# Kernel optimization log

Hardware: AMD Instinct MI355X
Metric: run time of the kernel (lower is better)

Reference implementation:

```python
import math
import jax
import jax.numpy as jnp
from jax import lax

D_MODEL = 1024
BATCH = 8
SEQ = 4096
DEPTH = 4

GRID_W = 64
EPS = 1e-6

S5_WIDTH = D_MODEL // 2
S5_GROUP = 16
S5_GROUPS = S5_WIDTH // S5_GROUP
S5_STATE = 64
S5_MAX_RE = -1e-4

HEAD_DIM = 64
N_Q_HEADS = (D_MODEL // 2) // HEAD_DIM
N_KV_HEADS = 2
Q_PER_KV = N_Q_HEADS // N_KV_HEADS
ATTN_WIDTH = N_Q_HEADS * HEAD_DIM
KV_WIDTH = N_KV_HEADS * HEAD_DIM
ROPE_AXIS_DIM = HEAD_DIM // 2
ROPE_FREQS = ROPE_AXIS_DIM // 2
ROPE_BASE = 10000.0
Q_BLOCK = 128

HYB_IN = S5_WIDTH + ATTN_WIDTH + 2 * KV_WIDTH
HYB_OUT = S5_WIDTH + ATTN_WIDTH

LRU_WIDTH = D_MODEL
LRU_HEADS = 16
LRU_BLOCK = LRU_WIDTH // LRU_HEADS
CONV_WIDTH = 4
CONV_LEFT = 2
LRU_C = 8.0

D_FF = 4 * D_MODEL

N_EVEN = (DEPTH + 1) // 2
N_ODD = DEPTH // 2


def rms_norm(x, w):
    xf = x.astype(jnp.float32)
    y = xf * lax.rsqrt(jnp.mean(xf * xf, axis=-1, keepdims=True) + EPS)
    return (y * w.astype(jnp.float32)).astype(x.dtype)


def _linear_combine(e1, e2):
    a1, b1 = e1
    a2, b2 = e2
    return a1 * a2, a2 * b1 + b2


def _complex_linear_combine(e1, e2):
    ar1, ai1, br1, bi1 = e1
    ar2, ai2, br2, bi2 = e2
    return (ar1 * ar2 - ai1 * ai2,
            ar1 * ai2 + ai1 * ar2,
            ar2 * br1 - ai2 * bi1 + br2,
            ar2 * bi1 + ai2 * br1 + bi2)


def s5_mixer(u, lam_re, lam_im, log_dt, b_re, b_im, c_re, c_im, d, glu_w, glu_b):
    bsz, seq, _ = u.shape
    f32 = jnp.float32
    uf = u.astype(f32).reshape(bsz, seq, S5_GROUPS, S5_GROUP)
    y = uf * d.astype(f32).reshape(S5_GROUPS, S5_GROUP)
    for direction in range(2):
        lr = jnp.minimum(lam_re[direction].astype(f32), S5_MAX_RE)
        li = lam_im[direction].astype(f32)
        dt = jnp.exp(log_dt[direction].astype(f32))[:, None]
        mag = jnp.exp(lr * dt)
        abar_re = mag * jnp.cos(li * dt)
        abar_im = mag * jnp.sin(li * dt)
        den = lr * lr + li * li
        nr = abar_re - 1.0
        f_re = (nr * lr + abar_im * li) / den
        f_im = (abar_im * lr - nr * li) / den
        br = b_re[direction].astype(f32)
        bi = b_im[direction].astype(f32)
        bb_re = f_re[..., None] * br - f_im[..., None] * bi
        bb_im = f_re[..., None] * bi + f_im[..., None] * br
        bu_re = jnp.einsum("bsgc,gpc->bsgp", uf, bb_re)
        bu_im = jnp.einsum("bsgc,gpc->bsgp", uf, bb_im)
        a_shape = (1, seq, S5_GROUPS, S5_STATE)
        _, _, h_re, h_im = lax.associative_scan(
            _complex_linear_combine,
            (jnp.broadcast_to(abar_re, a_shape), jnp.broadcast_to(abar_im, a_shape), bu_re, bu_im),
            reverse=(direction == 1), axis=1)
        y = y + (jnp.einsum("bsgp,gcp->bsgc", h_re, c_re[direction].astype(f32))
                 - jnp.einsum("bsgp,gcp->bsgc", h_im, c_im[direction].astype(f32)))
    y = y.reshape(bsz, seq, S5_WIDTH)
    g = jax.nn.gelu(y)
    out = g * jax.nn.sigmoid(g @ glu_w.astype(f32) + glu_b.astype(f32))
    return out.astype(u.dtype)


def axial_rope_tables(seq):
    rows = seq // GRID_W
    row_idx = jnp.repeat(jnp.arange(rows, dtype=jnp.float32), GRID_W)
    col_idx = jnp.tile(jnp.arange(GRID_W, dtype=jnp.float32), rows)
    inv_freq = ROPE_BASE ** (-jnp.arange(ROPE_FREQS, dtype=jnp.float32) / ROPE_FREQS)
    ang = jnp.stack([row_idx[:, None] * inv_freq, col_idx[:, None] * inv_freq], axis=1)
    return jnp.cos(ang), jnp.sin(ang)


def apply_axial_rope(x, cos, sin):
    shp = x.shape
    xs = x.reshape(shp[0], shp[1], shp[2], 2, 2, ROPE_FREQS)
    x1, x2 = xs[..., 0, :], xs[..., 1, :]
    c = cos[None, :, None]
    s = sin[None, :, None]
    return jnp.stack([x1 * c - x2 * s, x2 * c + x1 * s], axis=-2).reshape(shp)


def axial_gqa(q, k, v, q_norm, k_norm, cos, sin):
    bsz, seq, _ = q.shape
    f32 = jnp.float32
    qf = rms_norm(q.astype(f32).reshape(bsz, seq, N_Q_HEADS, HEAD_DIM), q_norm)
    kf = rms_norm(k.astype(f32).reshape(bsz, seq, N_KV_HEADS, HEAD_DIM), k_norm)
    qf = apply_axial_rope(qf, cos, sin) * (HEAD_DIM ** -0.5)
    kf = apply_axial_rope(kf, cos, sin)
    vf = v.astype(f32).reshape(bsz, seq, N_KV_HEADS, HEAD_DIM)
    n_blk = seq // Q_BLOCK
    qb = qf.reshape(bsz, n_blk, Q_BLOCK, N_KV_HEADS, Q_PER_KV, HEAD_DIM).transpose(1, 0, 2, 3, 4, 5)

    def block(q_blk):
        s = jnp.einsum("bqkgd,bskd->bkgqs", q_blk, kf)
        p = jax.nn.softmax(s, axis=-1)
        return jnp.einsum("bkgqs,bskd->bqkgd", p, vf)

    o = lax.map(block, qb)
    o = o.transpose(1, 0, 2, 3, 4, 5).reshape(bsz, seq, ATTN_WIDTH)
    return o.astype(q.dtype)


def rglru_mixer(z, conv_w, conv_b, ra_w, ra_b, ix_w, ix_b, lam):
    bsz, seq, _ = z.shape
    f32 = jnp.float32
    zf = z.astype(f32)
    gate, xr = zf[..., :LRU_WIDTH], zf[..., LRU_WIDTH:]
    xc = lax.conv_general_dilated(
        xr, conv_w.astype(f32)[:, None, :], window_strides=(1,),
        padding=[(CONV_LEFT, CONV_WIDTH - 1 - CONV_LEFT)],
        dimension_numbers=("NWC", "WIO", "NWC"),
        feature_group_count=LRU_WIDTH) + conv_b.astype(f32)
    xb = xc.reshape(bsz, seq, LRU_HEADS, LRU_BLOCK)
    hs = []
    for direction in range(2):
        r = jax.nn.sigmoid(jnp.einsum("bshi,hij->bshj", xb, ra_w[direction].astype(f32)).reshape(bsz, seq, LRU_WIDTH)
                           + ra_b[direction].astype(f32))
        i = jax.nn.sigmoid(jnp.einsum("bshi,hij->bshj", xb, ix_w[direction].astype(f32)).reshape(bsz, seq, LRU_WIDTH)
                           + ix_b[direction].astype(f32))
        log_a = -LRU_C * r * jax.nn.softplus(-lam[direction].astype(f32))
        a = jnp.exp(log_a)
        b = jnp.sqrt(-jnp.expm1(2.0 * log_a)) * (i * xc)
        _, h = lax.associative_scan(_linear_combine, (a, b), reverse=(direction == 1), axis=1)
        hs.append(h)
    y = hs[0] + hs[1]
    return (y * jax.nn.gelu(gate)).astype(z.dtype)


def setup_inputs(seed: int = 0) -> dict:
    key = jax.random.key(seed)
    keys = iter(jax.random.split(key, 48))

    def normal(shape, std):
        return std * jax.random.normal(next(keys), shape, jnp.float32)

    def uniform(shape, lo, hi):
        return jax.random.uniform(next(keys), shape, jnp.float32, lo, hi)

    D = D_MODEL
    x = normal((BATCH, SEQ, D), 1.0)
    c = normal((BATCH, D), 1.0)
    norm_w = 1.0 + normal((DEPTH, 2, D), 0.02)
    ada_w = normal((DEPTH, D, 6 * D), 0.1 * D ** -0.5)
    gate_offset = jnp.tile(jnp.repeat(jnp.array([0.0, 0.0, 1.0], jnp.float32), D), 2)
    ada_b = normal((DEPTH, 6 * D), 0.02) + gate_offset
    mlp_w1 = normal((DEPTH, D, D_FF), D ** -0.5)
    mlp_w2 = normal((DEPTH, D_FF, D), D_FF ** -0.5)
    final_norm_w = 1.0 + normal((D,), 0.02)

    hyb_w_in = normal((N_EVEN, D, HYB_IN), D ** -0.5)
    s5_lam_re = -0.5 + normal((N_EVEN, 2, S5_GROUPS, S5_STATE), 0.01)
    s5_lam_im = jnp.pi * jnp.arange(S5_STATE, dtype=jnp.float32) + normal((N_EVEN, 2, S5_GROUPS, S5_STATE), 0.01)
    s5_log_dt = uniform((N_EVEN, 2, S5_GROUPS), math.log(1e-3), math.log(1e-1))
    s5_b_re = normal((N_EVEN, 2, S5_GROUPS, S5_STATE, S5_GROUP), (2 * S5_GROUP) ** -0.5)
    s5_b_im = normal((N_EVEN, 2, S5_GROUPS, S5_STATE, S5_GROUP), (2 * S5_GROUP) ** -0.5)
    s5_c_re = normal((N_EVEN, 2, S5_GROUPS, S5_GROUP, S5_STATE), S5_STATE ** -0.5)
    s5_c_im = normal((N_EVEN, 2, S5_GROUPS, S5_GROUP, S5_STATE), S5_STATE ** -0.5)
    s5_d = normal((N_EVEN, S5_WIDTH), 1.0)
    s5_glu_w = normal((N_EVEN, S5_WIDTH, S5_WIDTH), S5_WIDTH ** -0.5)
    s5_glu_b = normal((N_EVEN, S5_WIDTH), 0.01)
    attn_q_norm = 1.0 + normal((N_EVEN, HEAD_DIM), 0.02)
    attn_k_norm = 1.0 + normal((N_EVEN, HEAD_DIM), 0.02)
    hyb_w_out = normal((N_EVEN, HYB_OUT, D), HYB_OUT ** -0.5)

    rec_w_in = normal((N_ODD, D, 2 * LRU_WIDTH), D ** -0.5)
    rec_conv_w = normal((N_ODD, CONV_WIDTH, LRU_WIDTH), CONV_WIDTH ** -0.5)
    rec_conv_b = normal((N_ODD, LRU_WIDTH), 0.01)
    rec_ra_w = normal((N_ODD, 2, LRU_HEADS, LRU_BLOCK, LRU_BLOCK), LRU_BLOCK ** -0.5)
    rec_ra_b = normal((N_ODD, 2, LRU_WIDTH), 0.01)
    rec_ix_w = normal((N_ODD, 2, LRU_HEADS, LRU_BLOCK, LRU_BLOCK), LRU_BLOCK ** -0.5)
    rec_ix_b = normal((N_ODD, 2, LRU_WIDTH), 0.01)
    a_c = uniform((N_ODD, 2, LRU_WIDTH), 0.9, 0.999)
    s = a_c ** (1.0 / LRU_C)
    rec_lam = jnp.log(s) - jnp.log1p(-s)
    rec_w_out = normal((N_ODD, LRU_WIDTH, D), LRU_WIDTH ** -0.5)

    return {"x": x, "c": c, "norm_w": norm_w, "ada_w": ada_w, "ada_b": ada_b,
            "mlp_w1": mlp_w1, "mlp_w2": mlp_w2, "final_norm_w": final_norm_w,
            "hyb_w_in": hyb_w_in, "s5_lam_re": s5_lam_re, "s5_lam_im": s5_lam_im,
            "s5_log_dt": s5_log_dt, "s5_b_re": s5_b_re, "s5_b_im": s5_b_im,
            "s5_c_re": s5_c_re, "s5_c_im": s5_c_im, "s5_d": s5_d,
            "s5_glu_w": s5_glu_w, "s5_glu_b": s5_glu_b,
            "attn_q_norm": attn_q_norm, "attn_k_norm": attn_k_norm, "hyb_w_out": hyb_w_out,
            "rec_w_in": rec_w_in, "rec_conv_w": rec_conv_w, "rec_conv_b": rec_conv_b,
            "rec_ra_w": rec_ra_w, "rec_ra_b": rec_ra_b, "rec_ix_w": rec_ix_w,
            "rec_ix_b": rec_ix_b, "rec_lam": rec_lam, "rec_w_out": rec_w_out}


def reference(x, c, norm_w, ada_w, ada_b, mlp_w1, mlp_w2, final_norm_w,
              hyb_w_in, s5_lam_re, s5_lam_im, s5_log_dt, s5_b_re, s5_b_im,
              s5_c_re, s5_c_im, s5_d, s5_glu_w, s5_glu_b,
              attn_q_norm, attn_k_norm, hyb_w_out,
              rec_w_in, rec_conv_w, rec_conv_b, rec_ra_w, rec_ra_b, rec_ix_w,
              rec_ix_b, rec_lam, rec_w_out):
    seq = x.shape[1]
    cos, sin = axial_rope_tables(seq)
    c_act = jax.nn.silu(c)
    h = x
    for layer in range(DEPTH):
        mod = (c_act @ ada_w[layer] + ada_b[layer])[:, None, :]
        sh1, sc1, g1, sh2, sc2, g2 = jnp.split(mod, 6, axis=-1)
        u = rms_norm(h, norm_w[layer, 0]) * (1.0 + sc1) + sh1
        if layer % 2 == 0:
            e = layer // 2
            z = u @ hyb_w_in[e]
            z_s5 = z[..., :S5_WIDTH]
            z_q = z[..., S5_WIDTH:S5_WIDTH + ATTN_WIDTH]
            z_k = z[..., S5_WIDTH + ATTN_WIDTH:S5_WIDTH + ATTN_WIDTH + KV_WIDTH]
            z_v = z[..., S5_WIDTH + ATTN_WIDTH + KV_WIDTH:]
            y_s5 = s5_mixer(z_s5, s5_lam_re[e], s5_lam_im[e], s5_log_dt[e], s5_b_re[e], s5_b_im[e],
                            s5_c_re[e], s5_c_im[e], s5_d[e], s5_glu_w[e], s5_glu_b[e])
            y_att = axial_gqa(z_q, z_k, z_v, attn_q_norm[e], attn_k_norm[e], cos, sin)
            mix = jnp.concatenate([y_s5, y_att], axis=-1) @ hyb_w_out[e]
        else:
# ... rest of the reference not shown
```

## Files before the change

kernel.hip:

```cpp
#include <hip/hip_runtime.h>
#include <hip/hip_bf16.h>
#include <hip/hip_cooperative_groups.h>
#include <cstdio>
#include <cstdint>
#include <cmath>
namespace cg = cooperative_groups;
__device__ __forceinline__ int otid() { int t = threadIdx.x; asm volatile("" : "+v"(t)); return t; }
__device__ __forceinline__ float shx(float v, int mask, int lane) { return __builtin_bit_cast(float, __builtin_amdgcn_ds_bpermute((lane ^ mask) << 2, __builtin_bit_cast(int, v))); }
namespace pg8 {
#define PG8_LAS __attribute__((address_space(3)))
typedef unsigned short bf16_t;
typedef short bf16x8 __attribute__((ext_vector_type(8)));
typedef float f32x4 __attribute__((ext_vector_type(4)));
typedef unsigned u32x4 __attribute__((ext_vector_type(4)));
constexpr int BM = 256, BK = 64, HALF = 128, HTB = HALF * BK * 2  , STAGE_BYTES = 8 * HTB, NXCD = 8, WGM = 8;

__host__ __device__ __forceinline__ int lds_byte(int r, int c) { const int st = (r >> 4) * 2 + (c >> 5), rr = r & 15, cc = c & 31, ob = rr * 64 + cc * 2; return st * 1024 + (ob ^ (((ob >> 9) & 1) << 5)); }
__host__ __device__ __forceinline__ void stage_rc(int b, int& R, int& C) { const int st = b / 1024, sb = b % 1024, swz = sb ^ (((sb >> 9) & 1) << 5); R = (st >> 1) * 16 + swz / 64; C = (st & 1) * 32 + (swz % 64) / 2; }
__host__ __device__ __forceinline__ int perm32(int rho) { const int n = rho >> 4, i = rho & 15; return 8 * (i >> 2) + 4 * n + (i & 3); }

struct Unit { int pm, pn; };
typedef unsigned u32x2 __attribute__((ext_vector_type(2)));
}
namespace pg8 {
// ... 576 lines not shown
__device__ __forceinline__ void skinny_gemm(const LAS float* Al, LAS float* red, const float* W, int ldw, int col0, float* out, int ldo, const float* bias, int tid) {
    const int wave = tid >> 6, lane = tid & 63;
    float acc[8];
#pragma unroll
    for (int b = 0; b < 8; ++b) acc[b] = 0.f;
    const float* wp = W + (size_t)(128 * wave) * ldw + col0 + lane;
#pragma unroll 8
    for (int k = 0; k < 128; ++k) {
        const float w = wp[(size_t)k * ldw];
#pragma unroll
        for (int b = 0; b < 8; ++b) acc[b] += Al[b * 1024 + 128 * wave + k] * w;
    }
#pragma unroll
    for (int b = 0; b < 8; ++b) red[(wave * 8 + b) * 64 + lane] = acc[b];
    __syncthreads();
    { const int b = tid >> 6; float s = 0.f;
#pragma unroll
      for (int w = 0; w < 8; ++w) s += red[(w * 8 + b) * 64 + lane];
      out[(size_t)b * ldo + col0 + lane] = s + (bias ? bias[col0 + lane] : 0.f); }
    __syncthreads();
}

__device__ __forceinline__ void s5_tables(int e, int g, const float* lam_re, const float* lam_im, const float* log_dt, const float* b_re, const float* b_im, const float* c_re, const float* c_im,
                                          bf16_t* TT, bf16_t* PT, f32x2* A32, LAS unsigned char* lds, int tid) {
    LAS f32x2* PW = (LAS f32x2*)lds;
    LAS f32x2* BB = PW + 2 * 64 * 33;
    LAS f32x2* CC = BB + 2 * 64 * 16;
    LAS float* KF = (LAS float*)(CC + 2 * 16 * 64);
    if (tid < 128) {
        const int d = tid >> 6, p = tid & 63;
        const int li_ = ((e * 2 + d) * 32 + g) * 64 + p;
        const double lr = (double)fminf(lam_re[li_], -1e-4f), li = (double)lam_im[li_];
        const double dt = dexp_small((double)log_dt[(e * 2 + d) * 32 + g] * 0.25); const double dt4 = (dt * dt) * (dt * dt);
        double ar1 = 1.0, ai1 = 0.0;
        for (int tau = 0; tau <= 32; ++tau) {
            const double mag = dexp_small((double)tau * lr * dt4);
            double c, s; dcis((double)tau * li * dt4, c, s);
            PW[(d * 64 + p) * 33 + tau] = mk2((float)(mag * c), (float)(mag * s));
            if (tau == 1) { ar1 = mag * c; ai1 = mag * s; }
            if (tau == 32) A32[(g * 2 + d) * 64 + p] = mk2((float)(mag * c), (float)(mag * s));
        }
        const double den = lr * lr + li * li, nr = ar1 - 1.0;
        const double fre = (nr * lr + ai1 * li) / den, fim = (ai1 * lr - nr * li) / den;
        for (int c = 0; c < 16; ++c) { const double br = (double)b_re[(size_t)li_ * 16 + c], bi = (double)b_im[(size_t)li_ * 16 + c];
            BB[(d * 64 + p) * 16 + c] = mk2((float)(fre * br - fim * bi), (float)(fre * bi + fim * br)); }
    }
#pragma unroll
    for (int i = 0; i < 4; ++i) { const int idx = tid + 512 * i; const int d = idx >> 10, r = idx & 1023;
        const size_t src = (size_t)((e * 2 + d) * 32 + g) * 1024 + r; CC[idx] = mk2(c_re[src], c_im[src]); }
    __syncthreads();
    {   const int d = tid >> 8, c = (tid >> 4) & 15, cp = tid & 15;
        float kacc[32];
#pragma unroll
        for (int t = 0; t < 32; ++t) kacc[t] = 0.f;
        for (int p = 0; p < 64; ++p) {
            const f32x2 cc = CC[(d * 16 + c) * 64 + p], bb = BB[(d * 64 + p) * 16 + cp];
            const float cbr = cc.x * bb.x - cc.y * bb.y, cbi = cc.x * bb.y + cc.y * bb.x;
#pragma unroll
            for (int t = 0; t < 32; ++t) { const f32x2 pw = PW[(d * 64 + p) * 33 + t]; kacc[t] += cbr * pw.x - cbi * pw.y; }
        }
#pragma unroll
        for (int t = 0; t < 32; ++t) KF[(d * 32 + t) * 256 + c * 16 + cp] = kacc[t];
    }
    __syncthreads();
    for (int i = 0; i < 64; ++i) {
        const int idx = tid + 512 * i, n = idx >> 6, ch = idx & 63, sl = ch >> 1, cp0 = (ch & 1) * 8, tl = n >> 4, c = n & 15;
        float v[8];
#pragma unroll
        for (int j = 0; j < 8; ++j) { float x = 0.f; if (tl >= sl) x += KF[(tl - sl) * 256 + c * 16 + cp0 + j]; if (sl >= tl) x += KF[(32 + sl - tl) * 256 + c * 16 + cp0 + j]; v[j] = x; }
        v4u o; o.x = pk2(v[0], v[1]); o.y = pk2(v[2], v[3]); o.z = pk2(v[4], v[5]); o.w = pk2(v[6], v[7]);
        *(v4u*)(TT + ((size_t)(g * 512 + n) * 768 + sl * 16 + cp0)) = o;
    }
    for (int i = 0; i < 32; ++i) {
        const int idx = tid + 512 * i, n = idx >> 5, ch = idx & 31, col0 = ch * 8, q = col0 >> 6, p0 = col0 & 63, d = q >> 1, tl = n >> 4, c = n & 15;
        const int tau = d == 0 ? tl + 1 : 32 - tl;
        float v[8];
#pragma unroll
        for (int j = 0; j < 8; ++j) { const f32x2 cc = CC[(d * 16 + c) * 64 + p0 + j], pw = PW[(d * 64 + p0 + j) * 33 + tau];
            const float wr_ = cc.x * pw.x - cc.y * pw.y, wi_ = cc.x * pw.y + cc.y * pw.x; v[j] = (q & 1) ? -wi_ : wr_; }
        v4u o; o.x = pk2(v[0], v[1]); o.y = pk2(v[2], v[3]); o.z = pk2(v[4], v[5]); o.w = pk2(v[6], v[7]);
        *(v4u*)(TT + ((size_t)(g * 512 + n) * 768 + 512 + col0)) = o;
    }
    for (int i = 0; i < 32; ++i) {
        const int idx = tid + 512 * i, n = idx >> 6, ch = idx & 63, sl = ch >> 1, cp0 = (ch & 1) * 8, d = n >> 7, ri = (n >> 6) & 1, p = n & 63;
        const int tau = d == 0 ? 31 - sl : sl;
        const f32x2 pw = PW[(d * 64 + p) * 33 + tau];
        float v[8];
#pragma unroll
        for (int j = 0; j < 8; ++j) { const f32x2 bb = BB[(d * 64 + p) * 16 + cp0 + j]; v[j] = ri ? (pw.x * bb.y + pw.y * bb.x) : (pw.x * bb.x - pw.y * bb.y); }
        v4u o; o.x = pk2(v[0], v[1]); o.y = pk2(v[2], v[3]); o.z = pk2(v[4], v[5]); o.w = pk2(v[6], v[7]);
        *(v4u*)(PT + ((size_t)(g * 256 + n) * 512 + sl * 16 + cp0)) = o;
    }
    __syncthreads();
}

__device__ __forceinline__ void rope_table(f32x2* gtab, int tid) {
    for (int idx = tid; idx < 1024; idx += NTHR) { const int pos = idx >> 4, f = idx & 15;
        const float invf = __builtin_amdgcn_exp2f(-(float)f * (13.287712379549449f / 16.0f));
        double c, s; dcis((double)((float)pos * invf), c, s); gtab[idx] = mk2((float)c, (float)s); }
}
__device__ __forceinline__ void qkprep_phase(bf16_t* Q, bf16_t* Kb, const float* qn, const float* kn, const f32x2* gtab, LAS unsigned char* lds, int tid, int gw, int ngw) {
    LAS f32x2* tab = (LAS f32x2*)lds;
    for (int idx = tid; idx < 1024; idx += NTHR) tab[idx] = gtab[idx];
    __syncthreads();
    const int lane = tid & 63, j = lane & 7;
    const int axis = j >> 2, fb = (j & 1) * 8; const bool second = (j & 2) != 0;
    const float C2 = 0.125f * 1.4426950408889634f;
    for (int it = gw; it < MTOK + MTOK / 4; it += ngw) {
        bf16_t* ptr; const float* nwp; int tok; float scale;
        if (it < MTOK) { tok = it; ptr = Q + (size_t)tok * 512 + lane * 8; nwp = qn; scale = C2; }
        else { tok = (it - MTOK) * 4 + (lane >> 4); ptr = Kb + (size_t)tok * 128 + (lane & 15) * 8; nwp = kn; scale = 1.0f; }
        const int s = tok & 4095, pos = axis == 0 ? (s >> 6) : (s & 63);
        const v4u raw = *(const v4u*)ptr;
        float x[8] = {bflo(raw.x), bfhi(raw.x), bflo(raw.y), bfhi(raw.y), bflo(raw.z), bfhi(raw.z), bflo(raw.w), bfhi(raw.w)};
        float ss = 0.f;
#pragma unroll
        for (int i = 0; i < 8; ++i) ss += x[i] * x[i];
        ss += shx(ss, 1, lane); ss += shx(ss, 2, lane); ss += shx(ss, 4, lane);
        const float rs = 1.0f / sqrtf(ss * (1.0f / 64.0f) + 1e-6f);
        const f32x4 w0 = *(const f32x4*)(nwp + j * 8), w1 = *(const f32x4*)(nwp + j * 8 + 4);
        float y[8], o[8];
#pragma unroll
        for (int i = 0; i < 8; ++i) y[i] = x[i] * rs * (i < 4 ? w0[i] : w1[i - 4]);
#pragma unroll
        for (int i = 0; i < 8; ++i) { const float pr = shx(y[i], 2, lane); const f32x2 cs = tab[pos * 16 + fb + i];
            o[i] = (second ? (y[i] * cs.x + pr * cs.y) : (y[i] * cs.x - pr * cs.y)) * scale; }
        v4u w; w.x = cvt_pk_bf16(o[0], o[1]); w.y = cvt_pk_bf16(o[2], o[3]); w.z = cvt_pk_bf16(o[4], o[5]); w.w = cvt_pk_bf16(o[6], o[7]);
        *(v4u*)ptr = w;
    }
}

__device__ __forceinline__ void s5_scan_phase(const float* E, bf16_t* AP, const f32x2* A32, int tid, int bid, int G) {
    for (int it = bid; it < 256; it += G) {
        const int g = it & 31, b = it >> 5;
        if (tid < 128) {
            const int d = tid >> 6, p = tid & 63;
            const f32x2 a = A32[(g * 2 + d) * 64 + p];
            const float* Eb = E + (size_t)(g * 1024 + b * 128) * 256 + d * 128 + p;
            bf16_t* Hb = AP + (size_t)(g * 1024 + b * 128) * 768 + 512 + d * 128 + p;
            float hr = 0.f, hi = 0.f;
            for (int kk = 0; kk < 128; kk += 8) {
                float er[8], ei[8];
#pragma unroll
                for (int j = 0; j < 8; ++j) { const int k = d ? 127 - (kk + j) : kk + j; er[j] = Eb[(size_t)k * 256]; ei[j] = Eb[(size_t)k * 256 + 64]; }
#pragma unroll
                for (int j = 0; j < 8; ++j) { const int k = d ? 127 - (kk + j) : kk + j;
                    Hb[(size_t)k * 768] = (bf16_t)f2bf(hr); Hb[(size_t)k * 768 + 64] = (bf16_t)f2bf(hi);
                    const float nr = a.x * hr - a.y * hi + er[j], ni = a.x * hi + a.y * hr + ei[j]; hr = nr; hi = ni; }
            }
        }
    }
}

__device__ __forceinline__ void rglru_phase(int o, const bf16_t* Z, bf16_t* HF, bf16_t* MIX, const float* conv_w, const float* conv_b, const float* ra_w, const float* ra_b,
                                            const float* ix_w, const float* ix_b, const float* lam, LAS unsigned char* lds, int tid, int bid, int G) {
    LAS bf16_t* XA = (LAS bf16_t*)lds;
    LAS float* SA = (LAS float*)(lds + 36864);
    LAS float* SB = SA + 256 * 33;
    LAS float* SEGA = SB + 256 * 33;
    LAS float* SEGB = SEGA + 512;
    LAS float* CAR = SEGB + 512;
    const int wave = tid >> 6, lane = tid & 63, n32 = lane & 31, hi = lane >> 5;
    for (int unit = bid; unit < 256; unit += G) {
        const int b = unit >> 5, hd = (unit & 31) >> 1, hf = unit & 1;
        const int ic0 = 64 * hd, oc0 = ic0 + 32 * hf, cg = tid & 7;
        float cw[4][8], cb[8];
#pragma unroll
        for (int i = 0; i < 8; ++i) { cb[i] = conv_b[o * 1024 + ic0 + 8 * cg + i];
#pragma unroll
            for (int j = 0; j < 4; ++j) cw[j][i] = conv_w[(o * 4 + j) * 1024 + ic0 + 8 * cg + i]; }
#pragma unroll 1
        for (int dir = 0; dir < 2; ++dir) {
            bf16x8 BR[4], BI[4];
#pragma unroll
            for (int ks = 0; ks < 4; ++ks)
#pragma unroll
                for (int i = 0; i < 8; ++i) { const int k = 16 * ks + 8 * hi + i; const size_t off = ((size_t)((o * 2 + dir) * 16 + hd) * 64 + k) * 64 + 32 * hf + n32;
                    BR[ks][i] = (short)f2bf(ra_w[off]); BI[ks][i] = (short)f2bf(ix_w[off]); }
            const int och = oc0 + n32;
            const float rab = ra_b[(o * 2 + dir) * 1024 + och], ixb = ix_b[(o * 2 + dir) * 1024 + och];
            const float lm = lam[(o * 2 + dir) * 1024 + och];
            const float sp8 = 8.0f * (fmaxf(-lm, 0.f) + log1pf(__expf(-fabsf(lm))));
            if (tid < 32) CAR[tid] = 0.f;
            __syncthreads();
#pragma unroll 1
            for (int ci = 0; ci < 16; ++ci) {
                const int c = dir ? 15 - ci : ci, t0 = 256 * c;
#pragma unroll 1
                for (int i4 = 0; i4 < 4; ++i4) {
                    const int tt = (tid >> 3) + 64 * i4, t = t0 + tt;
                    float xc[8];
#pragma unroll
                    for (int i = 0; i < 8; ++i) xc[i] = cb[i];
#pragma unroll
                    for (int j = 0; j < 4; ++j) { const int ts = t + j - 2;
                        if (ts >= 0 && ts < SEQ) { const v4u raw = *(const v4u*)(Z + (size_t)(b * SEQ + ts) * 2048 + 1024 + ic0 + 8 * cg);
                            xc[0] += cw[j][0] * bflo(raw.x); xc[1] += cw[j][1] * bfhi(raw.x); xc[2] += cw[j][2] * bflo(raw.y); xc[3] += cw[j][3] * bfhi(raw.y);
                            xc[4] += cw[j][4] * bflo(raw.z); xc[5] += cw[j][5] * bfhi(raw.z); xc[6] += cw[j][6] * bflo(raw.w); xc[7] += cw[j][7] * bfhi(raw.w); } }
                    v4u w; w.x = cvt_pk_bf16(xc[0], xc[1]); w.y = cvt_pk_bf16(xc[2], xc[3]); w.z = cvt_pk_bf16(xc[4], xc[5]); w.w = cvt_pk_bf16(xc[6], xc[7]);
                    *(LAS v4u*)(XA + tt * 72 + 8 * cg) = w;
                    if ((cg >> 2) == hf) {
#pragma unroll
                        for (int i = 0; i < 8; ++i) SB[tt * 33 + (8 * cg - 32 * hf) + i] = xc[i]; }
                }
                __syncthreads();
                f32x16 accR = {}, accI = {};
#pragma unroll
                for (int ks = 0; ks < 4; ++ks) { const bf16x8 a = *(const LAS bf16x8*)(XA + (32 * wave + n32) * 72 + 16 * ks + 8 * hi);
                    accR = __builtin_amdgcn_mfma_f32_32x32x16_bf16(a, BR[ks], accR, 0, 0, 0); accI = __builtin_amdgcn_mfma_f32_32x32x16_bf16(a, BI[ks], accI, 0, 0, 0); }
#pragma unroll
                for (int r = 0; r < 16; ++r) { const int tt = 32 * wave + (r & 3) + 8 * (r >> 2) + 4 * hi;
                    const float rr = sigmoidf_(accR[r] + rab), ii = sigmoidf_(accI[r] + ixb);
                    const float la = -sp8 * rr; const float av = __expf(la); const float bm = sqrtf(-expm1f(2.0f * la));
                    const float xcv = SB[tt * 33 + n32];
                    SA[tt * 33 + n32] = av; SB[tt * 33 + n32] = bm * ii * xcv; }
                __syncthreads();
                {   const int seg = tid >> 5, n = tid & 31;
                    float av[16], bv[16];
#pragma unroll
                    for (int i = 0; i < 16; ++i) { const int q = 16 * seg + i, tt = dir ? 255 - q : q; av[i] = SA[tt * 33 + n]; bv[i] = SB[tt * 33 + n]; }
                    float A = 1.f, Bv = 0.f;
#pragma unroll
                    for (int i = 0; i < 16; ++i) { Bv = av[i] * Bv + bv[i]; A *= av[i]; }
                    SEGA[seg * 32 + n] = A; SEGB[seg * 32 + n] = Bv;
                    __syncthreads();
                    float h = CAR[(ci & 1) * 32 + n];
                    for (int s = 0; s < seg; ++s) h = SEGA[s * 32 + n] * h + SEGB[s * 32 + n];
#pragma unroll
                    for (int i = 0; i < 16; ++i) { const int q = 16 * seg + i, tt = dir ? 255 - q : q; h = av[i] * h + bv[i]; SB[tt * 33 + n] = h; }
                    if (seg == 15) CAR[((ci + 1) & 1) * 32 + n] = h;
                }
                __syncthreads();
#pragma unroll 1
                for (int i2 = 0; i2 < 2; ++i2) { const int idx = tid + 512 * i2, tt = idx >> 2, c8 = (idx & 3) * 8; const size_t m = (size_t)b * SEQ + t0 + tt;
                    float hv[8];
#pragma unroll
                    for (int i = 0; i < 8; ++i) hv[i] = SB[tt * 33 + c8 + i];
                    if (dir == 0) { v4u w; w.x = cvt_pk_bf16(hv[0], hv[1]); w.y = cvt_pk_bf16(hv[2], hv[3]); w.z = cvt_pk_bf16(hv[4], hv[5]); w.w = cvt_pk_bf16(hv[6], hv[7]);
                        *(v4u*)(HF + m * 1024 + oc0 + c8) = w; }
                    else { const v4u f = *(const v4u*)(HF + m * 1024 + oc0 + c8), gt = *(const v4u*)(Z + m * 2048 + oc0 + c8);
                        const float y0 = (hv[0] + bflo(f.x)) * gelu_tanh(bflo(gt.x)), y1 = (hv[1] + bfhi(f.x)) * gelu_tanh(bfhi(gt.x));
                        const float y2 = (hv[2] + bflo(f.y)) * gelu_tanh(bflo(gt.y)), y3 = (hv[3] + bfhi(f.y)) * gelu_tanh(bfhi(gt.y));
                        const float y4 = (hv[4] + bflo(f.z)) * gelu_tanh(bflo(gt.z)), y5 = (hv[5] + bfhi(f.z)) * gelu_tanh(bfhi(gt.z));
                        const float y6 = (hv[6] + bflo(f.w)) * gelu_tanh(bflo(gt.w)), y7 = (hv[7] + bfhi(f.w)) * gelu_tanh(bfhi(gt.w));
                        v4u w; w.x = cvt_pk_bf16(y0, y1); w.y = cvt_pk_bf16(y2, y3); w.z = cvt_pk_bf16(y4, y5); w.w = cvt_pk_bf16(y6, y7);
                        *(v4u*)(MIX + m * 1024 + oc0 + c8) = w; }
                }
                __syncthreads();
            }
        }
    }
}
struct Args { const float* in[31]; float* out; unsigned char* ws; int ph_lo, ph_hi; };
enum { K_P0 = 0, K_P0B, K_INPROJ, K_S5E, K_ATTN, K_S5Y, K_GLU, K_RGLRU, K_OUTPROJ, K_MLP1, K_MLP2, K_FINAL };
constexpr int NPHASE = 29;
constexpr int PTAB_OFF = 146432, DESC_OFF = 146432 + 512;
typedef unsigned long long u64;
__device__ __forceinline__ u64 ldptr(const LAS u64* t, int i) { const u64 v = t[i]; const unsigned lo = __builtin_amdgcn_readfirstlane((unsigned)v), hi = __builtin_amdgcn_readfirstlane((unsigned)(v >> 32)); return ((u64)hi << 32) | lo; }
#define INP(i) ((const float*)ldptr(PTAB, (i)))
#define WSP(T, off) ((T*)(ws + (off)))

__global__ void __launch_bounds__(NTHR) fwd_mega(Args args) {
    extern __shared__ __attribute__((aligned(16))) unsigned char lds_raw[];
    LAS unsigned char* lds0 = (LAS unsigned char*)lds_raw;
    cg::grid_group grid = cg::this_grid();
    if (threadIdx.x == 0) { LAS u64* PT0 = (LAS u64*)(lds0 + PTAB_OFF);
#pragma unroll
        for (int i = 0; i < 31; ++i) PT0[i] = (u64)args.in[i];
        PT0[31] = (u64)args.out; PT0[32] = (u64)args.ws;
    }
    __syncthreads();
    const int ph_lo = args.ph_lo, ph_hi = args.ph_hi;

    if (ph_lo == 0) {
        const int tid = otid(), lane = tid & 63, wave = __builtin_amdgcn_readfirstlane(tid >> 6);
        const int G = gridDim.x, bid = blockIdx.x;
        const int vcu = (G % 8 == 0) ? (bid % 8) * (G / 8) + bid / 8 : bid;
        const int gw = vcu * NWAVES + wave, NGW = G * NWAVES;
        LAS unsigned char* lds = lds0; LAS u64* PTAB = (LAS u64*)(lds + PTAB_OFF);
        unsigned char* ws = (unsigned char*)ldptr(PTAB, 32);
        if (bid == 0) rope_table(WSP(f32x2, WS_ROPE), tid);

            for (int it = G - 1 - bid; it < 64; it += G) { const int ee = it >> 5, g = it & 31;
                s5_tables(ee, g, INP(9), INP(10), INP(11), INP(12), INP(13), INP(14), INP(15), WSP(bf16_t, WS_TT) + (size_t)ee * TT_LAYER, WSP(bf16_t, WS_PT) + (size_t)ee * PT_LAYER, WSP(f32x2, WS_A32) + ee * 4096, lds, tid); }
            {   LAS float* Al = (LAS float*)lds; LAS float* red = Al + 8192;
                bool loaded = false;
                for (int it = bid; it < 4 * 96; it += G) {
                    if (!loaded) { const float* cvec = INP(1); for (int i = tid; i < 8192; i += NTHR) { const float v = cvec[i]; Al[i] = v / (1.0f + __expf(-v)); } __syncthreads(); loaded = true; }
                    const int ll = it / 96, cbk = it % 96;
                    skinny_gemm(Al, red, INP(3) + (size_t)ll * 1024 * 6144, 6144, cbk * 64, WSP(float, WS_MOD) + (size_t)ll * 8 * 6144, 6144, INP(4) + (size_t)ll * 6144, tid);
                }
                __syncthreads();
            }
            {   LAS float* scr = (LAS float*)(lds + wave * 16384);
#pragma unroll 1
                for (int mi = 0; mi < 18; ++mi) {
                    const float* W; bf16_t* WT; int K, N;
                    if (mi < 2)       { W = INP(8) + (size_t)mi * 1024 * 1280; WT = WSP(bf16_t, WS_WHIN) + (size_t)mi * 1280 * 1024; K = 1024; N = 1280; }
                    else if (mi < 4)  { W = INP(21) + (size_t)(mi - 2) * 1024 * 1024; WT = WSP(bf16_t, WS_WHOUT) + (size_t)(mi - 2) * 1024 * 1024; K = 1024; N = 1024; }
                    else if (mi < 6)  { W = INP(17) + (size_t)(mi - 4) * 512 * 512; WT = WSP(bf16_t, WS_WGLU) + (size_t)(mi - 4) * 512 * 512; K = 512; N = 512; }
                    else if (mi < 8)  { W = INP(22) + (size_t)(mi - 6) * 1024 * 2048; WT = WSP(bf16_t, WS_WRIN) + (size_t)(mi - 6) * 2048 * 1024; K = 1024; N = 2048; }
                    else if (mi < 10) { W = INP(30) + (size_t)(mi - 8) * 1024 * 1024; WT = WSP(bf16_t, WS_WROUT) + (size_t)(mi - 8) * 1024 * 1024; K = 1024; N = 1024; }
                    else if (mi < 14) { W = INP(5) + (size_t)(mi - 10) * 1024 * 4096; WT = WSP(bf16_t, WS_W1) + (size_t)(mi - 10) * 4096 * 1024; K = 1024; N = 4096; }
                    else              { W = INP(6) + (size_t)(mi - 14) * 4096 * 1024; WT = WSP(bf16_t, WS_W2) + (size_t)(mi - 14) * 1024 * 4096; K = 4096; N = 1024; }
                    const int nit = (K / 64) * (N / 32);
                    for (int it = gw; it < nit; it += NGW) p0_transpose_item(W, K, N, WT, scr, it, lane);
                }
            }
    }
#pragma unroll 1
    for (int ph = (ph_lo > 1 ? ph_lo : 1); ph < ph_hi; ++ph) {
        if (ph > ph_lo) grid.sync();
        const int tid = otid(), lane = tid & 63, wave = __builtin_amdgcn_readfirstlane(tid >> 6);
        unsigned lb_ = 0; asm volatile("" : "+s"(lb_));
        LAS unsigned char* lds = lds0 + lb_; LAS u64* PTAB = (LAS u64*)(lds + PTAB_OFF); LAS u64* DESC = (LAS u64*)(lds + DESC_OFF);
        int G = gridDim.x, bid = blockIdx.x;
        asm volatile("" : "+s"(G), "+s"(bid));
        const int vcu = (G % 8 == 0) ? (bid % 8) * (G / 8) + bid / 8 : bid;
        const int gw = vcu * NWAVES + wave, NGW = G * NWAVES;
        u64 wsv_ = ldptr(PTAB, 32), outv_ = ldptr(PTAB, 31);
        asm volatile("" : "+s"(wsv_), "+s"(outv_));
        unsigned char* ws = (unsigned char*)wsv_;
        float* out = (float*)outv_;
        int kind, l = 0;
        if (ph == 0) kind = K_P0; else if (ph == 1) kind = K_P0B; else if (ph == NPHASE - 1) kind = K_FINAL;
        else { int q = ph - 2, sub; if (q < 8) { l = 0; sub = q; } else if (q < 13) { l = 1; sub = q - 8; } else if (q < 21) { l = 2; sub = q - 13; } else { l = 3; sub = q - 21; }
            if ((l & 1) == 0) kind = (sub == 0) ? K_INPROJ : (sub == 1) ? K_S5E : (sub == 2) ? K_ATTN : (sub == 3) ? K_S5Y : (sub == 4) ? K_GLU : (sub == 5) ? K_OUTPROJ : (sub == 6) ? K_MLP1 : K_MLP2;
            else kind = (sub == 0) ? K_INPROJ : (sub == 1) ? K_RGLRU : (sub == 2) ? K_OUTPROJ : (sub == 3) ? K_MLP1 : K_MLP2; }
        const int e = l >> 1;
        const bool even = (l & 1) == 0;

        if (kind == K_P0B) {
            {   LAS float* Al = (LAS float*)lds; LAS float* red = Al + 8192;
                for (int it = bid; it < 360; it += G) {
                    int r = it, ll = 0, n1b = 20;
                    for (ll = 0; ll < 4; ++ll) { n1b = (ll & 1) ? 32 : 20; if (r < n1b + 64) break; r -= n1b + 64; }
                    const bool first = r < n1b; const int cbk = first ? r : r - n1b;
                    const float* shp = WSP(float, WS_MOD) + (size_t)ll * 8 * 6144 + (first ? 0 : 3072);
                    __syncthreads();
                    for (int i = tid; i < 8192; i += NTHR) Al[i] = shp[(size_t)(i >> 10) * 6144 + (i & 1023)];
                    __syncthreads();
                    const float* W; int ldw; float* o; int ldo;
                    if (first) { if (ll & 1) { W = INP(22) + (size_t)(ll >> 1) * 1024 * 2048; ldw = 2048; } else { W = INP(8) + (size_t)(ll >> 1) * 1024 * 1280; ldw = 1280; } o = WSP(float, WS_SHW1) + (size_t)ll * 8 * 2048; ldo = 2048; }
                    else { W = INP(5) + (size_t)ll * 1024 * 4096; ldw = 4096; o = WSP(float, WS_SHW2) + (size_t)ll * 8 * 4096; ldo = 4096; }
                    skinny_gemm(Al, red, W, ldw, cbk * 64, o, ldo, nullptr, tid);
                }
            }
            {   const float* x = INP(0); const float* norm_w = INP(2); const float* MOD = WSP(float, WS_MOD); bf16_t* HW = WSP(bf16_t, WS_HW); float* ROWSS = WSP(float, WS_ROWSS);
                for (int m = gw; m < MTOK; m += NGW) {
                    const int b = m >> 12;
                    const f32x4* xr = (const f32x4*)(x + (size_t)m * DM) + lane;
                    float ss = 0.f;
#pragma unroll
                    for (int j = 0; j < 4; ++j) { const f32x4 v = xr[64 * j]; ss += (v[0] * v[0] + v[1] * v[1]) + (v[2] * v[2] + v[3] * v[3]);
                        const int col = 4 * lane + 256 * j;
                        const f32x4 nw = *(const f32x4*)(norm_w + col), sc = *(const f32x4*)(MOD + (size_t)b * 6144 + 1024 + col);
                        const f32x4 hw = v * nw * (sc + 1.0f);
                        v2u w; w.x = cvt_pk_bf16(hw[0], hw[1]); w.y = cvt_pk_bf16(hw[2], hw[3]); *(v2u*)(HW + (size_t)m * DM + col) = w; }
                    ss = wave_sum(ss, lane);
                    if (lane < 16) ROWSS[(size_t)m * 16 + lane] = lane == 0 ? ss : 0.f;
                }
            }
        } else if (kind == K_FINAL) {
            const float* final_w = INP(7); const float* ROWSS = WSP(float, WS_ROWSS);
            for (int m = gw; m < MTOK; m += NGW) {
                const float v = lane < 16 ? ROWSS[(size_t)m * 16 + lane] : 0.f;
                const float ss = wave_sum(v, lane);
                const float rstd = 1.0f / sqrtf(ss * (1.0f / 1024.0f) + 1e-6f);
                f32x4* orow = (f32x4*)(out + (size_t)m * DM) + lane;
#pragma unroll
                for (int j = 0; j < 4; ++j) { const f32x4 fw = *(const f32x4*)(final_w + 4 * lane + 256 * j); orow[64 * j] = orow[64 * j] * rstd * fw; }
            }
        } else if (kind == K_RGLRU) {
            rglru_phase(e, WSP(bf16_t, R_Z), WSP(bf16_t, R_HF), WSP(bf16_t, R_MIX), INP(23), INP(24), INP(25), INP(26), INP(27), INP(28), INP(29), lds, tid, bid, G);
        } else if (kind == K_ATTN) {
            s5_scan_phase(WSP(float, R_E), WSP(bf16_t, R_AP), WSP(f32x2, WS_A32) + e * 4096, tid, bid, G);
            const attn_body::AttnTensors AT{(const attn_body::bf16*)WSP(bf16_t, R_Q), (const attn_body::bf16*)WSP(bf16_t, R_K), (const attn_body::bf16*)WSP(bf16_t, R_V), (attn_body::bf16*)(WSP(bf16_t, R_MIX) + 512)};
            const attn_body::StaticOrder SO(G, bid);
            attn_body::attn_phase<attn_body::StaticOrder>((char*)lds_raw + lb_, AT, SO);
        } else {
            pg8::Gemm g{}; pg8::Sched S{}; pg8::Epi E{};
            S.G = G; S.c = bid; S.mode = 0; S.nM = 128; E.d = DESC;
            const float* mod_l = WSP(float, WS_MOD) + (size_t)l * 8 * 6144;
            u64 dv[15];
#pragma unroll
            for (int i = 0; i < 15; ++i) dv[i] = 0;
            if (kind == K_INPROJ) {
                g.A = WSP(bf16_t, WS_HW); g.lda = 1024; g.K = 1024; g.perm = 1; g.ldb = 1024;
                dv[0] = (u64)WSP(float, WS_ROWSS); dv[1] = (u64)(WSP(float, WS_SHW1) + (size_t)l * 8 * 2048); dv[14] = 2048;
                if (even) { g.Bt = WSP(bf16_t, WS_WHIN) + (size_t)e * 1280 * 1024; S.nN = 5; E.mode = pg8::EM_INA; dv[2] = (u64)WSP(bf16_t, R_AP); dv[3] = (u64)WSP(bf16_t, R_Q); dv[4] = (u64)WSP(bf16_t, R_K); dv[5] = (u64)WSP(bf16_t, R_V); }
                else { g.Bt = WSP(bf16_t, WS_WRIN) + (size_t)e * 2048 * 1024; S.nN = 8; E.mode = pg8::EM_INB; dv[2] = (u64)WSP(bf16_t, R_Z); }
            } else if (kind == K_S5E) {
                g.A = WSP(bf16_t, R_AP); g.lda = 768; g.K = 512; g.perm = 0; g.Bt = WSP(bf16_t, WS_PT) + (size_t)e * PT_LAYER; g.ldb = 512;
                S.mode = 1; S.nN = 1; E.mode = pg8::EM_S5E; dv[6] = (u64)WSP(float, R_E);
            } else if (kind == K_S5Y) {
                g.A = WSP(bf16_t, R_AP); g.lda = 768; g.K = 768; g.perm = 1; g.Bt = WSP(bf16_t, WS_TT) + (size_t)e * TT_LAYER; g.ldb = 768;
                S.mode = 2; S.nN = 2; E.mode = pg8::EM_S5Y; dv[2] = (u64)WSP(bf16_t, R_G); dv[13] = (u64)WSP(bf16_t, R_AP); dv[12] = (u64)(INP(16) + e * 512);
            } else if (kind == K_GLU) {
                g.A = WSP(bf16_t, R_G); g.lda = 512; g.K = 512; g.perm = 1; g.Bt = WSP(bf16_t, WS_WGLU) + (size_t)e * 512 * 512; g.ldb = 512;
                S.nN = 2; E.mode = pg8::EM_GLU; dv[2] = (u64)WSP(bf16_t, R_MIX); dv[13] = (u64)WSP(bf16_t, R_G); dv[12] = (u64)(INP(18) + e * 512);
            } else if (kind == K_OUTPROJ) {
                g.A = WSP(bf16_t, R_MIX); g.lda = 1024; g.K = 1024; g.perm = 0; g.Bt = (even ? WSP(bf16_t, WS_WHOUT) : WSP(bf16_t, WS_WROUT)) + (size_t)e * 1024 * 1024; g.ldb = 1024;
                S.nN = 4; E.mode = pg8::EM_RES; dv[6] = (u64)out; dv[7] = (l == 0) ? (u64)INP(0) : (u64)out; dv[8] = (u64)(mod_l + 2048);
                dv[9] = (u64)(INP(2) + (size_t)(l * 2 + 1) * 1024); dv[10] = (u64)(mod_l + 4096); dv[2] = (u64)WSP(bf16_t, WS_HW); dv[11] = (u64)WSP(float, WS_ROWSS);
            } else if (kind == K_MLP1) {
                g.A = WSP(bf16_t, WS_HW); g.lda = 1024; g.K = 1024; g.perm = 1; g.Bt = WSP(bf16_t, WS_W1) + (size_t)l * 4096 * 1024; g.ldb = 1024;
                S.nN = 16; E.mode = pg8::EM_MLP1; dv[0] = (u64)WSP(float, WS_ROWSS); dv[1] = (u64)(WSP(float, WS_SHW2) + (size_t)l * 8 * 4096); dv[14] = 4096; dv[2] = (u64)WSP(bf16_t, R_HID);
            } else {
                g.A = WSP(bf16_t, R_HID); g.lda = 4096; g.K = 4096; g.perm = 0; g.Bt = WSP(bf16_t, WS_W2) + (size_t)l * 1024 * 4096; g.ldb = 4096;
                S.nN = 4; E.mode = pg8::EM_RES; dv[6] = (u64)out; dv[7] = (u64)out; dv[8] = (u64)(mod_l + 5120);
                if (l < 3) { dv[9] = (u64)(INP(2) + (size_t)((l + 1) * 2) * 1024); dv[10] = (u64)(WSP(float, WS_MOD) + (size_t)(l + 1) * 8 * 6144 + 1024); }
                dv[2] = (u64)WSP(bf16_t, WS_HW); dv[11] = (u64)WSP(float, WS_ROWSS);
            }
            __syncthreads();
            if (tid == 0) {
#pragma unroll
                for (int i = 0; i < 15; ++i) DESC[i] = dv[i];
            }
            __syncthreads();
            S.nwg = (S.mode == 1) ? 128 : (S.mode == 2 ? 256 : S.nM * S.nN);
            pg8::gemm_phase<pg8::Epi, pg8::Sched, true, true>(lds, g, S, E);
            if (kind == K_S5E) { __syncthreads(); qkprep_phase(WSP(bf16_t, R_Q), WSP(bf16_t, R_K), INP(19) + e * 64, INP(20) + e * 64, WSP(f32x2, WS_ROPE), lds, tid, gw, NGW); }
        }
    }
}

extern "C" void kernel_launch(void* const* d_in, const int* in_sizes, int n_in, void* d_out, int out_size, void* d_ws, size_t ws_size, hipStream_t stream) {
    static int grid = 0;
    if (grid == 0) {
        int dev = 0, cus = 0, per_cu = 0;
        (void)hipGetDevice(&dev); (void)hipDeviceGetAttribute(&cus, hipDeviceAttributeMultiprocessorCount, dev);
        (void)hipFuncSetAttribute((const void*)fwd_mega, hipFuncAttributeMaxDynamicSharedMemorySize, LDS_BYTES);
        (void)hipOccupancyMaxActiveBlocksPerMultiprocessor(&per_cu, (const void*)fwd_mega, NTHR, LDS_BYTES);
        if (per_cu < 1) per_cu = 1;
        (void)hipGetLastError();
        grid = cus * per_cu;
        if (ws_size < WS_END) fprintf(stderr, "kernel_launch: workspace too small: %zu < %zu\n", ws_size, (size_t)WS_END);
        if (n_in != 31) fprintf(stderr, "kernel_launch: expected 31 inputs, got %d\n", n_in);
    }
    Args a{};
    for (int i = 0; i < 31; ++i) a.in[i] = (const float*)d_in[i];
    a.out = (float*)d_out; a.ws = (unsigned char*)d_ws; a.ph_lo = 0; a.ph_hi = NPHASE;
    void* kargs[] = {&a};
    hipError_t err = hipLaunchCooperativeKernel((const void*)fwd_mega, dim3(grid), dim3(NTHR), kargs, LDS_BYTES, stream);
    if (err != hipSuccess) fprintf(stderr, "cooperative launch failed: %s (grid %d)\n", hipGetErrorString(err), grid);
}
```

Baseline: 6.162 ms.

## Stage RG-LRU conv input through LDS with register prefetch and fast math

The RG-LRU phase now loads each 256-step chunk's conv input rows (with halo) into registers one chunk ahead and stages them in LDS. The depthwise conv then reads from LDS instead of issuing four overlapping global loads per row. The backward-direction gate and forward-state reads are issued early, and the sigmoid, GeLU, exp and sqrt calls use hardware exp2/rcp/sqrt approximations. One barrier per chunk is removed, and a DUP_PH macro is added to repeat a phase for timing experiments; it is off by default. The changes trade register pressure and slightly lower-precision transcendentals for fewer global loads and less latency in this phase.

After: 5.792 ms. -6.0%, faster.

```diff
diff --git a/kernel.hip b/kernel.hip
--- a/kernel.hip
+++ b/kernel.hip
@@ -752,6 +752,9 @@
     }
 }
 
+__device__ __forceinline__ float frcp(float x) { return __builtin_amdgcn_rcpf(x); }
+__device__ __forceinline__ float fsig(float x) { return frcp(1.0f + __builtin_amdgcn_exp2f(-1.4426950408889634f * x)); }
+__device__ __forceinline__ float fgelu(float x) { const float z = 0.7978845608028654f * (x + 0.044715f * x * x * x); return x * frcp(1.0f + __builtin_amdgcn_exp2f(-2.8853900817779268f * z)); }
 __device__ __forceinline__ void rglru_phase(int o, const bf16_t* Z, bf16_t* HF, bf16_t* MIX, const float* conv_w, const float* conv_b, const float* ra_w, const float* ra_b,
                                             const float* ix_w, const float* ix_b, const float* lam, LAS unsigned char* lds, int tid, int bid, int G) {
     LAS bf16_t* XA = (LAS bf16_t*)lds;
@@ -760,6 +763,7 @@
     LAS float* SEGA = SB + 256 * 33;
     LAS float* SEGB = SEGA + 512;
     LAS float* CAR = SEGB + 512;
+    LAS bf16_t* RAW = (LAS bf16_t*)(lds + 36864 + 67584 + 4096 + 256);
     const int wave = tid >> 6, lane = tid & 63, n32 = lane & 31, hi = lane >> 5;
     for (int unit = bid; unit < 256; unit += G) {
         const int b = unit >> 5, hd = (unit & 31) >> 1, hf = unit & 1;
@@ -769,6 +773,7 @@
         for (int i = 0; i < 8; ++i) { cb[i] = conv_b[o * 1024 + ic0 + 8 * cg + i];
 #pragma unroll
             for (int j = 0; j < 4; ++j) cw[j][i] = conv_w[(o * 4 + j) * 1024 + ic0 + 8 * cg + i]; }
+        const bf16_t* Zx = Z + (size_t)b * SEQ * 2048 + 1024 + ic0;
 #pragma unroll 1
         for (int dir = 0; dir < 2; ++dir) {
             bf16x8 BR[4], BI[4];
@@ -780,23 +785,42 @@
             const int och = oc0 + n32;
             const float rab = ra_b[(o * 2 + dir) * 1024 + och], ixb = ix_b[(o * 2 + dir) * 1024 + och];
             const float lm = lam[(o * 2 + dir) * 1024 + och];
-            const float sp8 = 8.0f * (fmaxf(-lm, 0.f) + log1pf(__expf(-fabsf(lm))));
+            const float sp8 = 8.0f * 1.4426950408889634f * (fmaxf(-lm, 0.f) + log1pf(__expf(-fabsf(lm))));
             if (tid < 32) CAR[tid] = 0.f;
-            __syncthreads();
+            v4u pre[5];
+            {   const int t0 = dir ? 256 * 15 : 0;
+#pragma unroll
+                for (int k = 0; k < 5; ++k) { const int idx = tid + 512 * k, r = idx >> 3, p8 = idx & 7, ts = t0 - 2 + r;
+                    pre[k] = (v4u){0u, 0u, 0u, 0u};
+                    if (idx < 2072 && ts >= 0 && ts < SEQ) pre[k] = *(const v4u*)(Zx + (size_t)ts * 2048 + 8 * p8); }
+            }
 #pragma unroll 1
             for (int ci = 0; ci < 16; ++ci) {
                 const int c = dir ? 15 - ci : ci, t0 = 256 * c;
-#pragma unroll 1
+                const int tid = otid(), wave = tid >> 6, lane = tid & 63, n32 = lane & 31, hi = lane >> 5, cg = tid & 7;
+#pragma unroll
+                for (int k = 0; k < 5; ++k) { const int idx = tid + 512 * k, r = idx >> 3, p8 = idx & 7; if (idx < 2072) *(LAS v4u*)(RAW + r * 72 + 8 * p8) = pre[k]; }
+                __syncthreads();
+                if (ci < 15) { const int tn = dir ? t0 - 256 : t0 + 256;
+#pragma unroll
+                    for (int k = 0; k < 5; ++k) { const int idx = tid + 512 * k, r = idx >> 3, p8 = idx & 7, ts = tn - 2 + r;
+                        pre[k] = (v4u){0u, 0u, 0u, 0u};
+                        if (idx < 2072 && ts >= 0 && ts < SEQ) pre[k] = *(const v4u*)(Zx + (size_t)ts * 2048 + 8 * p8); } }
+                v4u gtv[2], hfv[2];
+                if (dir) {
+#pragma unroll
+                    for (int i2 = 0; i2 < 2; ++i2) { const int idx = tid + 512 * i2, tt = idx >> 2, c8 = (idx & 3) * 8; const size_t m = (size_t)b * SEQ + t0 + tt;
+                        gtv[i2] = *(const v4u*)(Z + m * 2048 + oc0 + c8); hfv[i2] = *(const v4u*)(HF + m * 1024 + oc0 + c8); } }
+#pragma unroll 2
                 for (int i4 = 0; i4 < 4; ++i4) {
-                    const int tt = (tid >> 3) + 64 * i4, t = t0 + tt;
+                    const int tt = (tid >> 3) + 64 * i4;
                     float xc[8];
 #pragma unroll
                     for (int i = 0; i < 8; ++i) xc[i] = cb[i];
 #pragma unroll
-                    for (int j = 0; j < 4; ++j) { const int ts = t + j - 2;
-                        if (ts >= 0 && ts < SEQ) { const v4u raw = *(const v4u*)(Z + (size_t)(b * SEQ + ts) * 2048 + 1024 + ic0 + 8 * cg);
-                            xc[0] += cw[j][0] * bflo(raw.x); xc[1] += cw[j][1] * bfhi(raw.x); xc[2] += cw[j][2] * bflo(raw.y); xc[3] += cw[j][3] * bfhi(raw.y);
-                            xc[4] += cw[j][4] * bflo(raw.z); xc[5] += cw[j][5] * bfhi(raw.z); xc[6] += cw[j][6] * bflo(raw.w); xc[7] += cw[j][7] * bfhi(raw.w); } }
+                    for (int j = 0; j < 4; ++j) { const v4u raw = *(const LAS v4u*)(RAW + (tt + j) * 72 + 8 * cg);
+                        xc[0] += cw[j][0] * bflo(raw.x); xc[1] += cw[j][1] * bfhi(raw.x); xc[2] += cw[j][2] * bflo(raw.y); xc[3] += cw[j][3] * bfhi(raw.y);
+                        xc[4] += cw[j][4] * bflo(raw.z); xc[5] += cw[j][5] * bfhi(raw.z); xc[6] += cw[j][6] * bflo(raw.w); xc[7] += cw[j][7] * bfhi(raw.w); }
                     v4u w; w.x = cvt_pk_bf16(xc[0], xc[1]); w.y = cvt_pk_bf16(xc[2], xc[3]); w.z = cvt_pk_bf16(xc[4], xc[5]); w.w = cvt_pk_bf16(xc[6], xc[7]);
                     *(LAS v4u*)(XA + tt * 72 + 8 * cg) = w;
                     if ((cg >> 2) == hf) {
@@ -810,8 +834,8 @@
                     accR = __builtin_amdgcn_mfma_f32_32x32x16_bf16(a, BR[ks], accR, 0, 0, 0); accI = __builtin_amdgcn_mfma_f32_32x32x16_bf16(a, BI[ks], accI, 0, 0, 0); }
 #pragma unroll
                 for (int r = 0; r < 16; ++r) { const int tt = 32 * wave + (r & 3) + 8 * (r >> 2) + 4 * hi;
-                    const float rr = sigmoidf_(accR[r] + rab), ii = sigmoidf_(accI[r] + ixb);
-                    const float la = -sp8 * rr; const float av = __expf(la); const float bm = sqrtf(-expm1f(2.0f * la));
+                    const float rr = fsig(accR[r] + rab), ii = fsig(accI[r] + ixb);
+                    const float av = __builtin_amdgcn_exp2f(-sp8 * rr); const float bm = __builtin_amdgcn_sqrtf(fmaxf((1.0f - av) * (1.0f + av), 0.f));
                     const float xcv = SB[tt * 33 + n32];
                     SA[tt * 33 + n32] = av; SB[tt * 33 + n32] = bm * ii * xcv; }
                 __syncthreads();
@@ -831,29 +855,33 @@
                     if (seg == 15) CAR[((ci + 1) & 1) * 32 + n] = h;
                 }
                 __syncthreads();
-#pragma unroll 1
+#pragma unroll
                 for (int i2 = 0; i2 < 2; ++i2) { const int idx = tid + 512 * i2, tt = idx >> 2, c8 = (idx & 3) * 8; const size_t m = (size_t)b * SEQ + t0 + tt;
                     float hv[8];
 #pragma unroll
                     for (int i = 0; i < 8; ++i) hv[i] = SB[tt * 33 + c8 + i];
                     if (dir == 0) { v4u w; w.x = cvt_pk_bf16(hv[0], hv[1]); w.y = cvt_pk_bf16(hv[2], hv[3]); w.z = cvt_pk_bf16(hv[4], hv[5]); w.w = cvt_pk_bf16(hv[6], hv[7]);
                         *(v4u*)(HF + m * 1024 + oc0 + c8) = w; }
-                    else { const v4u f = *(const v4u*)(HF + m * 1024 + oc0 + c8), gt = *(const v4u*)(Z + m * 2048 + oc0 + c8);
-                        const float y0 = (hv[0] + bflo(f.x)) * gelu_tanh(bflo(gt.x)), y1 = (hv[1] + bfhi(f.x)) * gelu_tanh(bfhi(gt.x));
-                        const float y2 = (hv[2] + bflo(f.y)) * gelu_tanh(bflo(gt.y)), y3 = (hv[3] + bfhi(f.y)) * gelu_tanh(bfhi(gt.y));
-                        const float y4 = (hv[4] + bflo(f.z)) * gelu_tanh(bflo(gt.z)), y5 = (hv[5] + bfhi(f.z)) * gelu_tanh(bfhi(gt.z));
-                        const float y6 = (hv[6] + bflo(f.w)) * gelu_tanh(bflo(gt.w)), y7 = (hv[7] + bfhi(f.w)) * gelu_tanh(bfhi(gt.w));
+                    else { const v4u f = hfv[i2], gt = gtv[i2];
+                        const float y0 = (hv[0] + bflo(f.x)) * fgelu(bflo(gt.x)), y1 = (hv[1] + bfhi(f.x)) * fgelu(bfhi(gt.x));
+                        const float y2 = (hv[2] + bflo(f.y)) * fgelu(bflo(gt.y)), y3 = (hv[3] + bfhi(f.y)) * fgelu(bfhi(gt.y));
+                        const float y4 = (hv[4] + bflo(f.z)) * fgelu(bflo(gt.z)), y5 = (hv[5] + bfhi(f.z)) * fgelu(bfhi(gt.z));
+                        const float y6 = (hv[6] + bflo(f.w)) * fgelu(bflo(gt.w)), y7 = (hv[7] + bfhi(f.w)) * fgelu(bfhi(gt.w));
                         v4u w; w.x = cvt_pk_bf16(y0, y1); w.y = cvt_pk_bf16(y2, y3); w.z = cvt_pk_bf16(y4, y5); w.w = cvt_pk_bf16(y6, y7);
                         *(v4u*)(MIX + m * 1024 + oc0 + c8) = w; }
                 }
-                __syncthreads();
             }
+            __syncthreads();
         }
     }
 }
 struct Args { const float* in[31]; float* out; unsigned char* ws; int ph_lo, ph_hi; };
 enum { K_P0 = 0, K_P0B, K_INPROJ, K_S5E, K_ATTN, K_S5Y, K_GLU, K_RGLRU, K_OUTPROJ, K_MLP1, K_MLP2, K_FINAL };
 constexpr int NPHASE = 29;
+#ifndef DUP_PH
+#define DUP_PH (-1)
+#define NDUP 0
+#endif
 constexpr int PTAB_OFF = 146432, DESC_OFF = 146432 + 512;
 typedef unsigned long long u64;
 __device__ __forceinline__ u64 ldptr(const LAS u64* t, int i) { const u64 v = t[i]; const unsigned lo = __builtin_amdgcn_readfirstlane((unsigned)v), hi = __builtin_amdgcn_readfirstlane((unsigned)(v >> 32)); return ((u64)hi << 32) | lo; }
@@ -909,8 +937,9 @@
             }
     }
 #pragma unroll 1
-    for (int ph = (ph_lo > 1 ? ph_lo : 1); ph < ph_hi; ++ph) {
-        if (ph > ph_lo) grid.sync();
+    for (int step = (ph_lo > 1 ? ph_lo : 1); step < ph_hi + NDUP; ++step) {
+        if (step > ph_lo) grid.sync();
+        const int ph = (DUP_PH < 0 || step <= DUP_PH) ? step : (step <= DUP_PH + NDUP ? DUP_PH : step - NDUP);
         const int tid = otid(), lane = tid & 63, wave = __builtin_amdgcn_readfirstlane(tid >> 6);
         unsigned lb_ = 0; asm volatile("" : "+s"(lb_));
         LAS unsigned char* lds = lds0 + lb_; LAS u64* PTAB = (LAS u64*)(lds + PTAB_OFF); LAS u64* DESC = (LAS u64*)(lds + DESC_OFF);
```
